# Optimization experiments

Hardware: AMD Instinct MI355X
Metric: run time of the kernel (lower is better)

## Reference

```python
"""Hybrid bidirectional encoder layer (Hymba-style parallel head groups), one shared weight set applied to two request groups.

Per layer (sandwich RMSNorm + adaLN shift/scale/gate from a per-sequence conditioning vector c):
  x <- x + 1/2 * gate1 * RMSNorm_post(SwiGLU_1(mod(RMSNorm_pre(x))))
  x <- x + gate2 * RMSNorm_post(W_out [PoolMixer(z_pool) | BiRWKV7(z_rwkv)]),  z = mod(RMSNorm_pre(x)) @ W_in
  x <- x + 1/2 * gate3 * RMSNorm_post(SwiGLU_2(mod(RMSNorm_pre(x))))
Inputs: x_prompt (BATCH, SEQ, D_MODEL), x_sample (DEC_BATCH, DEC_SEQ, D_MODEL),
        c_prompt (BATCH, D_MODEL), c_sample (DEC_BATCH, D_MODEL), weights with leading DEPTH axis.
Outputs: (y_prompt (BATCH, SEQ, D_MODEL), y_sample (DEC_BATCH, DEC_SEQ, D_MODEL)).
"""
import jax, jax.numpy as jnp
from jax import lax

D_MODEL = 1024
BATCH = 8
SEQ = 4096
DEPTH = 1
DEC_BATCH = 8
DEC_SEQ = 8192

D_POOL = D_MODEL // 2
D_RWKV = D_MODEL - D_POOL
POOL_WINDOWS = (2, 4, 8, 16)
N_POOL_GROUPS = len(POOL_WINDOWS)
POOL_GROUP = D_POOL // N_POOL_GROUPS
HEAD_DIM = 64
N_HEADS = D_RWKV // HEAD_DIM
R_DECAY = 64
R_AAA = 64
R_GATE = 160
N_DIR = 2
D_FF = 2816
P_RWKV = 3 * D_RWKV + N_DIR * R_DECAY + N_DIR * R_AAA + R_GATE
P_IN = D_POOL + P_RWKV
N_MOD = 9
RMS_EPS = 1e-6
GN_EPS = 64e-5
L2_EPS = 1e-12


def rmsnorm(x, g):
    x32 = x.astype(jnp.float32)
    y = x32 * lax.rsqrt(jnp.mean(x32 * x32, axis=-1, keepdims=True) + RMS_EPS) * g.astype(jnp.float32)
    return y.astype(x.dtype)


def modulate(h, shift, scale):
    return h * (1 + scale) + shift


def swiglu(h, w1, w3, w2):
    return (jax.nn.silu(h @ w1) * (h @ w3)) @ w2


def token_shift(z, mu):
    prev = jnp.pad(z[:, :-1], ((0, 0), (1, 0), (0, 0)))
    nxt = jnp.pad(z[:, 1:], ((0, 0), (0, 1), (0, 0)))
    return z + (0.5 * (prev + nxt) - z) * mu


def pool_mixer(z, pool_w, pool_scale):
    B, T, _ = z.shape
    z = z.astype(jnp.float32)
    cs = jnp.concatenate([jnp.zeros((B, 1, D_POOL), jnp.float32), jnp.cumsum(z, axis=1)], axis=1)
    t = jnp.arange(T)
    outs = []
    for gi, win in enumerate(POOL_WINDOWS):
        sl = slice(gi * POOL_GROUP, (gi + 1) * POOL_GROUP)
        lo = jnp.clip(t - win // 2, 0, T)
        hi = jnp.clip(t + win // 2, 0, T)
        csg = cs[..., sl]
        wsum = jnp.take(csg, hi, axis=1) - jnp.take(csg, lo, axis=1)
        count = (hi - lo).astype(jnp.float32)[None, :, None]
        outs.append(wsum / count - z[..., sl])
    p = jnp.stack(outs, axis=2)
    p = jnp.einsum('btgc,gcd->btgd', p, pool_w.astype(jnp.float32))
    return p.reshape(B, T, D_POOL) * pool_scale.astype(jnp.float32)


def wkv_scan(r, decay, k, v, kk, a, reverse):
    B, T, H, N = r.shape
    xs = tuple(jnp.moveaxis(t_, 1, 0) for t_ in (r, decay, k, v, -kk, kk * a))

    def step(S, inp):
        r_t, w_t, k_t, v_t, na_t, b_t = inp
        sa = jnp.einsum('bhvk,bhk->bhv', S, na_t)
        S = S * w_t[:, :, None, :] + sa[..., None] * b_t[:, :, None, :] + v_t[..., None] * k_t[:, :, None, :]
        y = jnp.einsum('bhvk,bhk->bhv', S, r_t)
        return S, y

    S0 = jnp.zeros((B, H, N, N), jnp.float32)
    _, y = lax.scan(step, S0, xs, reverse=reverse)
    return jnp.moveaxis(y, 0, 1)


def rwkv7_mixer(z, w0, w2, a0, a2, g2, k_k, k_a, r_k, lnx_g, lnx_b):
    B, T, _ = z.shape
    f32 = jnp.float32
    z = z.astype(f32)
    hd = lambda t_: t_.reshape(t_.shape[:-1] + (N_HEADS, HEAD_DIM))
    r = hd(z[..., 0:D_RWKV])
    k = hd(z[..., D_RWKV:2 * D_RWKV])
    v = hd(z[..., 2 * D_RWKV:3 * D_RWKV])
    o = 3 * D_RWKV
    zw = (z[..., o:o + R_DECAY], z[..., o + R_DECAY:o + 2 * R_DECAY])
    o += 2 * R_DECAY
    za = (z[..., o:o + R_AAA], z[..., o + R_AAA:o + 2 * R_AAA])
    o += 2 * R_AAA
    zg = z[..., o:o + R_GATE]
    kkh = hd(k_k.astype(f32))
    kah = hd(k_a.astype(f32))
    rkh = hd(r_k.astype(f32))
    kk = k * kkh
    kk = kk / jnp.maximum(jnp.sqrt(jnp.sum(kk * kk, axis=-1, keepdims=True)), L2_EPS)
    ys = []
    bonus = []
    for d in range(N_DIR):
        w_log = -jax.nn.softplus(-(w0[d].astype(f32) + jnp.tanh(zw[d]) @ w2[d].astype(f32))) - 0.5
        decay = hd(jnp.exp(-jnp.exp(w_log)))
        a = hd(jax.nn.sigmoid(a0[d].astype(f32) + za[d] @ a2[d].astype(f32)))
        k_d = k * (1 + (a - 1) * kah)
        ys.append(wkv_scan(r, decay, k_d, v, kk, a, reverse=(d == 1)))
        bonus.append(jnp.sum(r * k_d * rkh, axis=-1, keepdims=True) * v)
    y = ys[0] + ys[1]
    mean = jnp.mean(y, axis=-1, keepdims=True)
    var = jnp.mean(jnp.square(y - mean), axis=-1, keepdims=True)
    y = (y - mean) * lax.rsqrt(var + GN_EPS) * hd(lnx_g.astype(f32)) + hd(lnx_b.astype(f32))
    g = jax.nn.sigmoid(zg) @ g2.astype(f32)
    return (y + bonus[0] + bonus[1]).reshape(B, T, D_RWKV) * g


def encoder_layer(x, c, ada_w, ada_b, n1_pre, n1_post, f1_w1, f1_w3, f1_w2,
                  nm_pre, nm_post, w_in, shift_mu, pool_w, pool_scale,
                  w0, w2, a0, a2, g2, k_k, k_a, r_k, lnx_g, lnx_b, w_out,
                  n2_pre, n2_post, f2_w1, f2_w3, f2_w2):
    B = x.shape[0]
    mod = (jax.nn.silu(c) @ ada_w + ada_b).reshape(B, N_MOD, D_MODEL)[:, :, None, :]
    h = modulate(rmsnorm(x, n1_pre), mod[:, 0], mod[:, 1])
    x = x + 0.5 * mod[:, 2] * rmsnorm(swiglu(h, f1_w1, f1_w3, f1_w2), n1_post)
    h = modulate(rmsnorm(x, nm_pre), mod[:, 3], mod[:, 4])
    z = h @ w_in
    zp = z[..., :D_POOL]
    zr = token_shift(z[..., D_POOL:], shift_mu)
    m = jnp.concatenate([pool_mixer(zp, pool_w, pool_scale),
                         rwkv7_mixer(zr, w0, w2, a0, a2, g2, k_k, k_a, r_k, lnx_g, lnx_b)], axis=-1)
    m = m.astype(x.dtype) @ w_out
    x = x + mod[:, 5] * rmsnorm(m, nm_post)
    h = modulate(rmsnorm(x, n2_pre), mod[:, 6], mod[:, 7])
    x = x + 0.5 * mod[:, 8] * rmsnorm(swiglu(h, f2_w1, f2_w3, f2_w2), n2_post)
    return x


def encoder_trunk(x, c, params):
    for i in range(DEPTH):
        x = encoder_layer(x, c, *[p[i] for p in params])
    return x


def setup_inputs(seed: int = 0) -> dict:
    key = jax.random.key(seed)
    ks = iter(jax.random.split(key, 48))
    f32 = jnp.float32
    nrm = lambda shape, scale: scale * jax.random.normal(next(ks), shape, f32)
    L, D, F = DEPTH, D_MODEL, D_FF
    return {
        "x_prompt": nrm((BATCH, SEQ, D), 1.0),
        "x_sample": nrm((DEC_BATCH, DEC_SEQ, D), 1.0),
        "c_prompt": nrm((BATCH, D), 1.0),
        "c_sample": nrm((DEC_BATCH, D), 1.0),
        "ada_w": nrm((L, D, N_MOD * D), 0.5 * D ** -0.5),
        "ada_b": nrm((L, N_MOD * D), 0.01),
        "n1_pre": 1.0 + nrm((L, D), 0.05),
        "n1_post": 1.0 + nrm((L, D), 0.05),
        "f1_w1": nrm((L, D, F), D ** -0.5),
        "f1_w3": nrm((L, D, F), D ** -0.5),
        "f1_w2": nrm((L, F, D), F ** -0.5),
        "nm_pre": 1.0 + nrm((L, D), 0.05),
        "nm_post": 1.0 + nrm((L, D), 0.05),
        "w_in": nrm((L, D, P_IN), D ** -0.5),
        "shift_mu": jax.random.uniform(next(ks), (L, P_RWKV), f32),
        "pool_w": nrm((L, N_POOL_GROUPS, POOL_GROUP, POOL_GROUP), POOL_GROUP ** -0.5),
        "pool_scale": 1.0 + nrm((L, D_POOL), 0.1),
        "w0": -1.0 + nrm((L, N_DIR, D_RWKV), 0.5),
        "w2": nrm((L, N_DIR, R_DECAY, D_RWKV), R_DECAY ** -0.5),
        "a0": nrm((L, N_DIR, D_RWKV), 0.5),
        "a2": nrm((L, N_DIR, R_AAA, D_RWKV), 0.5 * R_AAA ** -0.5),
        "g2": nrm((L, R_GATE, D_RWKV), R_GATE ** -0.5),
        "k_k": 0.85 + nrm((L, D_RWKV), 0.05),
        "k_a": 1.0 + nrm((L, D_RWKV), 0.05),
        "r_k": nrm((L, D_RWKV), 0.5),
        "lnx_g": 1.0 + nrm((L, D_RWKV), 0.05),
        "lnx_b": nrm((L, D_RWKV), 0.01),
        "w_out": nrm((L, D, D), D ** -0.5),
        "n2_pre": 1.0 + nrm((L, D), 0.05),
        "n2_post": 1.0 + nrm((L, D), 0.05),
        "f2_w1": nrm((L, D, F), D ** -0.5),
        "f2_w3": nrm((L, D, F), D ** -0.5),
        "f2_w2": nrm((L, F, D), F ** -0.5),
    }


def reference(x_prompt, x_sample, c_prompt, c_sample, ada_w, ada_b, n1_pre, n1_post, f1_w1, f1_w3, f1_w2,
              nm_pre, nm_post, w_in, shift_mu, pool_w, pool_scale,
              w0, w2, a0, a2, g2, k_k, k_a, r_k, lnx_g, lnx_b, w_out,
              n2_pre, n2_post, f2_w1, f2_w3, f2_w2):
    params = (ada_w, ada_b, n1_pre, n1_post, f1_w1, f1_w3, f1_w2,
              nm_pre, nm_post, w_in, shift_mu, pool_w, pool_scale,
              w0, w2, a0, a2, g2, k_k, k_a, r_k, lnx_g, lnx_b, w_out,
              n2_pre, n2_post, f2_w1, f2_w3, f2_w2)
    y_prompt = encoder_trunk(x_prompt, c_prompt, params)
    y_sample = encoder_trunk(x_sample, c_sample, params)
    return (y_prompt, y_sample)
```

## Files before the change

### kernel.hip

```cpp
#include <hip/hip_runtime.h>
#include <hip/hip_cooperative_groups.h>
#include <cstdio>
namespace cg = cooperative_groups;

#ifndef ONE_LAUNCH
#define ONE_LAUNCH 1
#endif

typedef unsigned short bf16_t;
typedef short bf16x8 __attribute__((ext_vector_type(8)));
typedef float f32x4 __attribute__((ext_vector_type(4)));
typedef float f32x2 __attribute__((ext_vector_type(2)));
#define LAS __attribute__((address_space(3)))

constexpr int D = 1024, FF = 2816, NTOK = 98304, NPROMPT = 32768, ZLD = 2560, PINW = 2464;
constexpr int NTHR = 512;
constexpr int SMEM_BYTES = 162304;

struct Params {
  const float *x_prompt, *x_sample, *c_prompt, *c_sample, *ada_w, *ada_b, *n1_pre, *n1_post, *f1_w1, *f1_w3, *f1_w2,
      *nm_pre, *nm_post, *w_in, *shift_mu, *pool_w, *pool_scale, *w0, *w2, *a0, *a2, *g2, *k_k, *k_a, *r_k, *lnx_g, *lnx_b,
      *w_out, *n2_pre, *n2_post, *f2_w1, *f2_w3, *f2_w2;
  float* out;
  char* ws;
};
#define PREF const __attribute__((address_space(4))) Params&
constexpr size_t al256(size_t b) { return (b + 255) & ~(size_t)255; }
constexpr size_t OFF_W13A = 0;
constexpr size_t OFF_W13B = OFF_W13A + al256((size_t)2 * FF * D * 2);
constexpr size_t OFF_W2A = OFF_W13B + al256((size_t)2 * FF * D * 2);
constexpr size_t OFF_W2B = OFF_W2A + al256((size_t)D * FF * 2);
constexpr size_t OFF_WINT = OFF_W2B + al256((size_t)D * FF * 2);
constexpr size_t OFF_WOUTT = OFF_WINT + al256((size_t)ZLD * D * 2);
constexpr size_t OFF_MOD = OFF_WOUTT + al256((size_t)D * D * 2);
constexpr size_t OFF_SBON = OFF_MOD + al256((size_t)16 * 9216 * 4);
constexpr size_t OFF_RH = OFF_SBON + al256((size_t)NTOK * 16 * 4);
constexpr size_t OFF_RY = OFF_RH + al256((size_t)NTOK * D * 2);
constexpr size_t OFF_RU = OFF_RY + al256((size_t)NTOK * D * 2);
constexpr size_t OFF_ALORA = OFF_RU + al256((size_t)NTOK * FF * 2);
constexpr size_t WS_NEED = OFF_ALORA + al256((size_t)NTOK * 256 * 2);
#define P_W13A ((bf16_t*)(p.ws + OFF_W13A))
#define P_W13B ((bf16_t*)(p.ws + OFF_W13B))
#define P_W2A ((bf16_t*)(p.ws + OFF_W2A))
#define P_W2B ((bf16_t*)(p.ws + OFF_W2B))
#define P_WINT ((bf16_t*)(p.ws + OFF_WINT))
#define P_WOUTT ((bf16_t*)(p.ws + OFF_WOUTT))
#define P_MOD ((float*)(p.ws + OFF_MOD))
#define P_SBON ((float*)(p.ws + OFF_SBON))
#define P_RH ((bf16_t*)(p.ws + OFF_RH))
#define P_RY ((bf16_t*)(p.ws + OFF_RY))
#define P_RU ((bf16_t*)(p.ws + OFF_RU))
#define P_ALORA ((bf16_t*)(p.ws + OFF_ALORA))

typedef __bf16 bf16x2_t __attribute__((ext_vector_type(2)));
__device__ __forceinline__ unsigned cvt_pk_bf16(float lo, float hi) {
  f32x2 v = {lo, hi};
  bf16x2_t b = __builtin_convertvector(v, bf16x2_t);
  return __builtin_bit_cast(unsigned, b);
}
__device__ __forceinline__ float bf_lo(unsigned u) { return __uint_as_float(u << 16); }
__device__ __forceinline__ float bf_hi(unsigned u) { return __uint_as_float(u & 0xffff0000u); }
__device__ __forceinline__ float bf2f(bf16_t b) { return __uint_as_float(((unsigned)b) << 16); }
__device__ __forceinline__ void unpack8(uint4 v, float* o) {
  o[0] = bf_lo(v.x); o[1] = bf_hi(v.x); o[2] = bf_lo(v.y); o[3] = bf_hi(v.y);
  o[4] = bf_lo(v.z); o[5] = bf_hi(v.z); o[6] = bf_lo(v.w); o[7] = bf_hi(v.w);
}
__device__ __forceinline__ uint4 pack8(const float* o) {
  uint4 v; v.x = cvt_pk_bf16(o[0], o[1]); v.y = cvt_pk_bf16(o[2], o[3]); v.z = cvt_pk_bf16(o[4], o[5]); v.w = cvt_pk_bf16(o[6], o[7]);
  return v;
}
__device__ __forceinline__ float sigmoidf_(float x) { return __builtin_amdgcn_rcpf(1.f + __expf(-x)); }
template <int CTRL> __device__ __forceinline__ float dpp_f(float x) {
  return __int_as_float(__builtin_amdgcn_update_dpp(0, __float_as_int(x), CTRL, 0xf, 0xf, false));
}
__device__ __forceinline__ float row16_sum(float x) {
  x += dpp_f<0x128>(x); x += dpp_f<0x124>(x); x += dpp_f<0x122>(x); x += dpp_f<0x121>(x);
  return x;
}
template <class T> __device__ __forceinline__ T sel(bool c, T a, T b) { return c ? a : b; }
__device__ __forceinline__ int opaque_tid_w(int wid) {
  int l;
  asm volatile("v_mbcnt_lo_u32_b32 %0, -1, 0\n\tv_mbcnt_hi_u32_b32 %0, -1, %0" : "=v"(l));
  return wid * 64 + l;
}
#define opaque_tid() opaque_tid_w(wid_u)
__device__ __forceinline__ float wave_sum(float v) {
  v = row16_sum(v);
  const float a = __int_as_float(__builtin_amdgcn_readlane(__float_as_int(v), 0)), b = __int_as_float(__builtin_amdgcn_readlane(__float_as_int(v), 16));
  const float c = __int_as_float(__builtin_amdgcn_readlane(__float_as_int(v), 32)), d = __int_as_float(__builtin_amdgcn_readlane(__float_as_int(v), 48));
  return (a + b) + (c + d);
}
__device__ __forceinline__ float quad_sum(float x) { x += dpp_f<0xB1>(x); x += dpp_f<0x4E>(x); return x; }
__device__ __forceinline__ int seq_start(int s) { return s < 8 ? s * 4096 : NPROMPT + (s - 8) * 8192; }
__device__ __forceinline__ void row_seq(int row, int& s, int& t, int& T) {
  if (row < NPROMPT) { s = row >> 12; t = row & 4095; T = 4096; }
  else { int r = row - NPROMPT; s = 8 + (r >> 13); t = r & 8191; T = 8192; }
}

__device__ __forceinline__ void tr_tile(const float* __restrict__ src, int ldsrc, int k0, int n0, int nvalid, bf16_t* __restrict__ dst, int ldd,
                        int kdst0, int mode, float* sm, const int tid) {
#pragma unroll
  for (int i = 0; i < 2; ++i) {
    const int r = (tid >> 4) + 32 * i, c = (tid & 15) * 4;
    float4 v = make_float4(0.f, 0.f, 0.f, 0.f);
    if (n0 + c < nvalid) v = *(const float4*)(src + (size_t)(k0 + r) * ldsrc + n0 + c);
    float* d = sm + r * 65 + c;
    d[0] = v.x; d[1] = v.y; d[2] = v.z; d[3] = v.w;
  }
  __syncthreads();
  {
    const int n = tid >> 3, kc = (tid & 7) * 8;
    float o[8];
#pragma unroll
    for (int j = 0; j < 8; ++j) o[j] = sm[(kc + j) * 65 + n];
    int nn = n0 + n, drow;
    const int c32 = nn & 31, slot = 16 * ((c32 >> 2) & 1) + 4 * (c32 >> 3) + (c32 & 3);
    if (mode == 0) drow = (nn & ~31) + slot;
    else drow = 256 * (nn >> 7) + (mode == 2 ? 128 : 0) + ((nn & 127) & ~31) + slot;
    *(uint4*)(dst + (size_t)drow * ldd + kdst0 + k0 + kc) = pack8(o);
  }
  __syncthreads();
}

__device__ __forceinline__ void prep_phase(PREF p, char* smem, const int wid_u) {
  float* sm = (float*)smem;
  const int tid = opaque_tid();
  constexpr int N_MOD = 144, N_EFF = 128, N_W13 = 4 * 704, N_W2 = 2 * 704, N_WIN = 640, N_WOUT = 128;
  constexpr int TOTAL = N_MOD + N_EFF + N_W13 + N_W2 + N_WIN + N_WOUT;
  for (int item = blockIdx.x; item < TOTAL; item += gridDim.x) {
    int it = item;
    if (it < N_MOD) {
      const int j0 = it * 64;
      float* sc = sm;
      float* red = sm + 16384;
      for (int idx = tid; idx < 16384; idx += NTHR) {
        const int s = idx >> 10, k = idx & 1023;
        const float* cp_ = p.c_prompt; const float* cs_ = p.c_sample;
        const float c = s < 8 ? cp_[s * 1024 + k] : cs_[(s - 8) * 1024 + k];
        sc[idx] = c / (1.f + __expf(-c));
      }
      __syncthreads();
      const int col = tid & 63, kg = tid >> 6;
      float acc[16];
#pragma unroll
      for (int s = 0; s < 16; ++s) acc[s] = 0.f;
      for (int k = kg * 128; k < kg * 128 + 128; ++k) {
        const float w = p.ada_w[(size_t)k * 9216 + j0 + col];
#pragma unroll
        for (int s = 0; s < 16; ++s) acc[s] += sc[s * 1024 + k] * w;
      }
#pragma unroll
      for (int s = 0; s < 16; ++s) red[(kg * 16 + s) * 64 + col] = acc[s];
      __syncthreads();
      for (int o = tid; o < 1024; o += NTHR) {
        const int s = o >> 6, c2 = o & 63;
        float v = p.ada_b[j0 + c2];
#pragma unroll
        for (int g = 0; g < 8; ++g) v += red[(g * 16 + s) * 64 + c2];
        P_MOD[s * 9216 + j0 + c2] = v;
      }
      __syncthreads();
      continue;
    }
    it -= N_MOD;
    if (it < N_EFF) {
      const int g = it >> 5, itile = (it >> 4) & 1, ntile = it & 15;
      float* As = sm;
      float* Bs = sm + 64 * 129;
      for (int idx = tid; idx < 64 * 128; idx += NTHR) {
        const int i = idx >> 7, j = idx & 127;
        As[i * 129 + j] = p.pool_w[((size_t)g * 128 + itile * 64 + i) * 128 + j] * p.pool_scale[g * 128 + j];
      }
      for (int idx = tid; idx < 128 * 64; idx += NTHR) {
        const int j = idx >> 6, nn = idx & 63;
        Bs[j * 65 + nn] = p.w_out[(size_t)(g * 128 + j) * 1024 + ntile * 64 + nn];
      }
      __syncthreads();
      const int i = tid >> 3, nn0 = (tid & 7) * 8;
      float acc[8];
#pragma unroll
      for (int q = 0; q < 8; ++q) acc[q] = 0.f;
      for (int j = 0; j < 128; ++j) {
        const float a = As[i * 129 + j];
#pragma unroll
        for (int q = 0; q < 8; ++q) acc[q] += a * Bs[j * 65 + nn0 + q];
      }
#pragma unroll
      for (int q = 0; q < 8; ++q)
      {
        const int nn = ntile * 64 + nn0 + q, c32 = nn & 31, slot = 16 * ((c32 >> 2) & 1) + 4 * (c32 >> 3) + (c32 & 3);
        P_WOUTT[(size_t)((nn & ~31) + slot) * 1024 + g * 128 + itile * 64 + i] = (bf16_t)(cvt_pk_bf16(acc[q], 0.f) & 0xffff);
      }
      __syncthreads();
      continue;
    }
    it -= N_EFF;
    if (it < N_W13) {
      const int which = it / 704, r = it % 704;
      const int kt = r / 44, ntl = r % 44;
      const float* src = sel(which < 2, sel(which == 0, p.f1_w1, p.f1_w3), sel(which == 2, p.f2_w1, p.f2_w3));
      bf16_t* dst = sel(which < 2, P_W13A, P_W13B);
      tr_tile(src, FF, kt * 64, ntl * 64, FF, dst, D, 0, (which & 1) ? 2 : 1, sm, tid);
      continue;
    }
    it -= N_W13;
    if (it < N_W2) {
      const int which = it / 704, r = it % 704;
      const int kt = r / 16, ntl = r % 16;
      tr_tile(sel(which != 0, p.f2_w2, p.f1_w2), D, kt * 64, ntl * 64, D, sel(which != 0, P_W2B, P_W2A), FF, 0, 0, sm, tid);
      continue;
    }
    it -= N_W2;
    if (it < N_WIN) {
      const int kt = it / 40, ntl = it % 40;
      tr_tile(p.w_in, PINW, kt * 64, ntl * 64, PINW, P_WINT, D, 0, 0, sm, tid);
      continue;
    }
    it -= N_WIN;
    {
      const int kt = it / 16, ntl = it % 16;
      tr_tile(p.w_out + (size_t)512 * 1024, D, kt * 64, ntl * 64, D, P_WOUTT, D, 512, 0, sm, tid);
    }
  }
}

template <int MODE>
__device__ __forceinline__ void row_phase(const float* __restrict__ xp, const float* __restrict__ xs, float* __restrict__ xout,
                          const bf16_t* __restrict__ y, bf16_t* __restrict__ h, const float* __restrict__ mod,
                          const float* __restrict__ npost, const float* __restrict__ npre, int gate_idx, float cgate, int shift_idx, const int wid_u) {
  const int tid_ = opaque_tid();
  const int lane = tid_ & 63;
  const int gw = blockIdx.x * 8 + (tid_ >> 6), GW = gridDim.x * 8;
  for (int chunk = gw; chunk < NTOK / 16; chunk += GW) {
    const int row0 = chunk * 16;
    int s, t, T;
    row_seq(row0, s, t, T);
    const float* md = mod + s * 9216;
    f32x4 Am[4], Bm[4], Gm[4];
#pragma unroll
    for (int i = 0; i < 4; ++i) {
      const int c = i * 256 + lane * 4;
      if (MODE != 2) {
        f32x4 np = *(const f32x4*)(npre + c), sc = *(const f32x4*)(md + (shift_idx + 1) * 1024 + c);
        Am[i] = np * (sc + 1.f);
        Bm[i] = *(const f32x4*)(md + shift_idx * 1024 + c);
      }
      if (MODE != 0) {
        f32x4 g = *(const f32x4*)(md + gate_idx * 1024 + c), po = *(const f32x4*)(npost + c);
        Gm[i] = g * po * cgate;
      }
    }
    for (int r = 0; r < 16; ++r) {
      const int row = row0 + r;
      const float* xr = (row < NPROMPT) ? xp + (size_t)row * D : xs + (size_t)(row - NPROMPT) * D;
      f32x4 xv[4];
#pragma unroll
      for (int i = 0; i < 4; ++i) xv[i] = *(const f32x4*)(xr + i * 256 + lane * 4);
      if (MODE != 0) {
        f32x4 yv[4];
        float ss = 0.f;
#pragma unroll
        for (int i = 0; i < 4; ++i) {
          uint2 u = *(const uint2*)(y + (size_t)row * D + i * 256 + lane * 4);
          yv[i] = (f32x4){bf_lo(u.x), bf_hi(u.x), bf_lo(u.y), bf_hi(u.y)};
          ss += yv[i][0] * yv[i][0] + yv[i][1] * yv[i][1] + yv[i][2] * yv[i][2] + yv[i][3] * yv[i][3];
        }
        ss = wave_sum(ss);
        const float rs = rsqrtf(ss * (1.f / 1024.f) + 1e-6f);
#pragma unroll
        for (int i = 0; i < 4; ++i) {
          xv[i] = xv[i] + Gm[i] * yv[i] * rs;
          *(f32x4*)(xout + (size_t)row * D + i * 256 + lane * 4) = xv[i];
        }
      }
      if (MODE != 2) {
        float ss = 0.f;
#pragma unroll
        for (int i = 0; i < 4; ++i) ss += xv[i][0] * xv[i][0] + xv[i][1] * xv[i][1] + xv[i][2] * xv[i][2] + xv[i][3] * xv[i][3];
        ss = wave_sum(ss);
        const float rs = rsqrtf(ss * (1.f / 1024.f) + 1e-6f);
#pragma unroll
        for (int i = 0; i < 4; ++i) {
          f32x4 hv = xv[i] * rs * Am[i] + Bm[i];
          uint2 u; u.x = cvt_pk_bf16(hv[0], hv[1]); u.y = cvt_pk_bf16(hv[2], hv[3]);
          *(uint2*)(h + (size_t)row * D + i * 256 + lane * 4) = u;
        }
      }
    }
  }
}

constexpr int BM = 256, BK = 64, HALF = 128, NXCD = 8, WGM = 8, HT = HALF * BK;
__device__ __forceinline__ int lds_byte(int r, int c) {
  int st = (r >> 4) * 2 + (c >> 5), rr = r & 15, cc = c & 31, ob = rr * 64 + cc * 2;
  return st * 1024 + (ob ^ (((ob >> 9) & 1) << 5));
}
__device__ __forceinline__ void stage_rc(int b, int& R, int& C) {
  int st = b / 1024, sb = b % 1024, swz = sb ^ (((sb >> 9) & 1) << 5);
  R = (st >> 1) * 16 + swz / 64; C = (st & 1) * 32 + (swz % 64) / 2;
}

__device__ __forceinline__ bool gemm_unit(int i, int nM, int nN, int nwg, int& pm, int& pn) {
  const long L = (long)i * gridDim.x + blockIdx.x;
  if (L >= nwg) return false;
  int wgid = (int)L;
  { int q = nwg / NXCD, r = nwg % NXCD, xcd = wgid % NXCD, off = wgid / NXCD;
    wgid = (xcd < r ? xcd * (q + 1) : r * (q + 1) + (xcd - r) * q) + off; }
  const int nig = WGM * nN, gid = wgid / nig, fm = gid * WGM, gsz = min(nM - fm, WGM);
  pm = fm + ((wgid % nig) % gsz); pn = (wgid % nig) / gsz;
  return true;
}

__device__ __forceinline__ void gemm_phase(const bf16_t* __restrict__ A, const bf16_t* __restrict__ Bt, bf16_t* __restrict__ C, int M, int N, int K,
                                           int ldc, const int EPI, char* smem, const int wid_u) {
  const int nM = M / BM, nN = N / BM, nwg = nM * nN;
  const int tid = opaque_tid();
  LAS bf16_t* shm = (LAS bf16_t*)smem;
#define SA(b, h) (shm + ((b) * 2 + (h)) * HT)
#define SB(b, h) (shm + (4 + (b) * 2 + (h)) * HT)
#define STG(P, GB) do { const char* _gb = (GB); \
    _Pragma("unroll") for (int _i = 0; _i < 2; ++_i) { \
      __builtin_amdgcn_global_load_lds((const unsigned*)(_gb + voff[_i]), \
        (LAS unsigned*)((LAS char*)(P) + ldsw + _i * 8192), 16, 0, 0); } } while (0)
#define LDA(dst, b, h) _Pragma("unroll") for (int m = 0; m < 4; ++m) _Pragma("unroll") for (int k = 0; k < 2; ++k) \
    dst[m][k] = *(const LAS bf16x8*)((LAS char*)SA(b, h) + aoff + m * 2048 + k * 1024)
#define LDB(dst, b, h) _Pragma("unroll") for (int n = 0; n < 2; ++n) _Pragma("unroll") for (int k = 0; k < 2; ++k) \
    dst[n][k] = *(const LAS bf16x8*)((LAS char*)SB(b, h) + boff + n * 2048 + k * 1024)
#define MMA(ai, bj, At_, Bt_) do { __builtin_amdgcn_s_setprio(1); \
    _Pragma("unroll") for (int m = 0; m < 4; ++m) _Pragma("unroll") for (int n = 0; n < 2; ++n) _Pragma("unroll") for (int k = 0; k < 2; ++k) \
      acc[ai][bj][m][n] = __builtin_amdgcn_mfma_f32_16x16x32_bf16(Bt_[n][k], At_[m][k], acc[ai][bj][m][n], 0, 0, 0); \
    __builtin_amdgcn_s_setprio(0); } while (0)
#define WAIT_V(n) asm volatile("s_waitcnt vmcnt(" #n ")" ::: "memory")
#define WAIT_L(n) asm volatile("s_waitcnt lgkmcnt(" #n ")" ::: "memory")
#define BAR __builtin_amdgcn_s_barrier()
#define SCHED __builtin_amdgcn_sched_barrier(0)
  const int wid = __builtin_amdgcn_readfirstlane(tid >> 6), lane = tid & 63, wr = wid >> 2, wc = wid & 3, fr = lane & 15, fq = lane >> 4;
  const int aoff = lds_byte(wr * 64 + fr, fq * 8), boff = lds_byte(wc * 32 + fr, fq * 8);
  unsigned voff[2];
  const int ldsw = wid * 1024;
#pragma unroll
  for (int _i = 0; _i < 2; ++_i) { int _r, _c; stage_rc(tid * 16 + _i * 8192, _r, _c); voff[_i] = (unsigned)(_r * K + _c) * 2u; }
  const int nt = K / BK;
  const size_t kstep = (size_t)BK * 2, hstep = (size_t)HALF * K * 2, tstep = 2 * hstep;
// ... 385 lines not shown
              *(f32x4*)(stepbuf + 1 * SV + j * 64 + cq * 16 + q * 4) = (f32x4){kd[q * 4], kd[q * 4 + 1], kd[q * 4 + 2], kd[q * 4 + 3]};
            }
          }
        } else {
          shift16(ra, cst + 3 * 64 + cq * 16, cst + 1 * 64 + cq * 16, v16);
#pragma unroll
          for (int q = 0; q < 4; ++q) *(f32x4*)(stepbuf + 2 * SV + j * 64 + cq * 16 + q * 4) = (f32x4){v16[q * 4], v16[q * 4 + 1], v16[q * 4 + 2], v16[q * 4 + 3]};
          shift16(rb, cst + 4 * 64 + cq * 16, cst + 8 * 64 + cq * 16, v16);
#pragma unroll
          for (int q = 0; q < 4; ++q) *(f32x4*)(stepbuf + 5 * SV + j * 64 + cq * 16 + q * 4) = (f32x4){v16[q * 4], v16[q * 4 + 1], v16[q * 4 + 2], v16[q * 4 + 3]};
        }
      }
      if (c > 0) {
        const int ip = (c - 1) * 32 + hn * 16 + fr, tp = d ? T - 1 - ip : ip;
        *(uint2*)(yout + (size_t)(r0seq + tp) * 512 + h * 64 + mt * 16 + fq * 4) = y_def;
        if (role == 2 && cq == 0) { const int is_ = (c - 1) * 32 + th * 16 + tl, tg = d ? T - 1 - is_ : is_; P_SBON[((size_t)(r0seq + tg) * 8 + h) * 2 + d] = sb_def; }
      }
      if (role < 3 && c + 1 < nch) {
        const int is2 = (c + 1) * 32 + th * 16 + tl;
        const int t2 = d ? T - 1 - is2 : is2;
        const int row2 = r0seq + t2;
        if (role == 2) load_raw16(ra, z, row2, t2, T, colA);
        if (role >= 1) load_raw16(rb, z, row2, t2, T, colB);
        if (role < 2) {
          const int is3 = (c + 1) * 32 + th * 16 + fr, t3 = d ? T - 1 - is3 : is3;
          const bf16_t* ap = P_ALORA + (unsigned)((r0seq + t3) * 256 + alo);
          ra.c0 = *(const uint4*)ap; ra.c1 = *(const uint4*)(ap + 32);
        }
      }
      lds_barrier();
      {
        const int k = lane, seg = wave;
        const float* sw = stepbuf + 0 * SV + k;
        const float P15 = sw[15 * 64];
        const float hiF = seg >= 4 ? P15 : 1.f;
        float P[5];
        P[0] = seg == 0 ? 1.f : sw[(4 * seg - 1) * 64] * (seg > 4 ? P15 : 1.f);
#pragma unroll
        for (int i = 0; i < 4; ++i) P[i + 1] = sw[(4 * seg + i) * 64] * hiF;
        const float PL = sw[31 * 64] * P15;
        if (role == 2) {
          const int j = th * 16 + tl;
          float bs = 0.f;
#pragma unroll
          for (int q = 0; q < 16; ++q) bs += stepbuf[2 * SV + j * 64 + cq * 16 + q] * stepbuf[1 * SV + j * 64 + cq * 16 + q] * cst[7 * 64 + cq * 16 + q];
          bs = quad_sum(bs);
          sb_def = bs;
        }
        f32x4 bb, kb, at, vv;
#pragma unroll
        for (int i = 0; i < 4; ++i) {
          const int t = 4 * seg + i;
          const float inv = __builtin_amdgcn_rcpf(P[i + 1]);
          const float a_ = P[i] * stepbuf[3 * SV + t * 64 + k];
          const float rraw = stepbuf[2 * SV + t * 64 + k], kraw = stepbuf[1 * SV + t * 64 + k];
          const float r_ = P[i + 1] * rraw;
          const float b_ = stepbuf[4 * SV + t * 64 + k] * inv;
          const float k_ = kraw * inv;

          At[t * 72 + k] = (bf16_t)(cvt_pk_bf16(a_, 0.f) & 0xffff);
          Rt[t * 72 + k] = (bf16_t)(cvt_pk_bf16(r_, 0.f) & 0xffff);
          Bt[t * 72 + k] = (bf16_t)(cvt_pk_bf16(b_, 0.f) & 0xffff);
          Kt[t * 72 + k] = (bf16_t)(cvt_pk_bf16(k_, 0.f) & 0xffff);
          bb[i] = b_ * PL; kb[i] = k_ * PL; at[i] = a_;
          vv[i] = stepbuf[5 * SV + t * 64 + k];
        }
        *(uint2*)(Bb + k * 40 + 4 * seg) = pack4(bb);
        *(uint2*)(Kb + k * 40 + 4 * seg) = pack4(kb);
        *(uint2*)(VT + k * 40 + 4 * seg) = pack4(vv);
        *(uint2*)(AtTb + k * 40 + 4 * seg) = pack4(at);
        if (seg == 0) PLs[k] = PL;
      }
      lds_barrier();
      {
        const int mat = wave >> 1, mts = wave & 1;
        const bf16_t* As = (mat & 1) ? Kt : Bt;
        const bf16_t* Bs = (mat & 2) ? Rt : At;
        f32x4 acc[2] = {};
#pragma unroll
        for (int ks = 0; ks < 2; ++ks) {
          const bf16x8 a = ldfrag(As, 72, mts * 16, ks * 32, fr, fq);
#pragma unroll
          for (int nt = 0; nt < 2; ++nt) acc[nt] = MFMA16(a, ldfrag(Bs, 72, nt * 16, ks * 32, fr, fq), acc[nt]);
        }
#pragma unroll
        for (int nt = 0; nt < 2; ++nt) {
          const int tcol = nt * 16 + fr;
          f32x4 v = acc[nt];
#pragma unroll
          for (int jj = 0; jj < 4; ++jj) {
            const int srow = mts * 16 + fq * 4 + jj;
            const bool keep = (mat & 2) ? (srow <= tcol) : (srow < tcol);
            v[jj] = keep ? v[jj] : 0.f;
          }
          if (mat == 0) {
#pragma unroll
            for (int jj = 0; jj < 4; ++jj) Nab[(mts * 16 + fq * 4 + jj) * 32 + tcol] = v[jj];
          } else {
            bf16_t* dst = mat == 1 ? NakT : mat == 2 ? NbrT : NkrT;
            *(uint2*)(dst + tcol * 40 + mts * 16 + fq * 4) = pack4(v);
          }
        }
      }
      lds_barrier();
      if (wave == 0) {
        const int irow = lane >> 1, hb = lane & 1, blk = lane >> 5, il = irow & 15;
        float x[8];
#pragma unroll
        for (int i = 0; i < 8; ++i) x[i] = (hb * 8 + i == il) ? 1.f : 0.f;
        const float* nb = Nab + (blk * 16) * 32 + blk * 16 + hb * 8;
        solve16<0>(x, nb);
#pragma unroll
        for (int i = 0; i < 8; ++i) TT[(blk * 16 + hb * 8 + i) * 40 + blk * 16 + il] = (bf16_t)(cvt_pk_bf16(x[i], 0.f) & 0xffff);
        if (blk == 0) *(uint4*)(T11b + il * 40 + hb * 8) = pack8(x);
        __builtin_amdgcn_wave_barrier();
        const f32x4 zero = {0.f, 0.f, 0.f, 0.f};
        bf16x8 zf;
#pragma unroll
        for (int i = 0; i < 8; ++i) zf[i] = 0;
        bf16x8 n12 = zf, t22 = zf, t11 = zf;
        if (fq < 2) {
          float o[8];
          const f32x4 n0 = *(const f32x4*)(Nab + fr * 32 + 16 + fq * 8), n1 = *(const f32x4*)(Nab + fr * 32 + 16 + fq * 8 + 4);
          o[0] = n0[0]; o[1] = n0[1]; o[2] = n0[2]; o[3] = n0[3]; o[4] = n1[0]; o[5] = n1[1]; o[6] = n1[2]; o[7] = n1[3];
          uint4 u = pack8(o);
          n12 = *reinterpret_cast<bf16x8*>(&u);
          t22 = *reinterpret_cast<const bf16x8*>(TT + (16 + fr) * 40 + 16 + fq * 8);
          t11 = *reinterpret_cast<const bf16x8*>(T11b + fr * 40 + fq * 8);
        }
        const f32x4 m1 = MFMA16(n12, t22, zero);
        *(uint2*)(M1T + fr * 40 + fq * 4) = pack4(m1);
        __builtin_amdgcn_wave_barrier();
        bf16x8 m1f = zf;
        if (fq < 2) m1f = *reinterpret_cast<const bf16x8*>(M1T + fr * 40 + fq * 8);
        const f32x4 t12 = MFMA16(t11, m1f, zero);
        *(uint2*)(TT + (16 + fr) * 40 + fq * 4) = pack4(t12);
      } else if (wave == 1) {
        unsigned z0;
        asm volatile("v_mov_b32 %0, 0" : "=v"(z0));
        *(uint2*)(TT + (lane >> 2) * 40 + 16 + (lane & 3) * 4) = make_uint2(z0, z0);
      } else if (wave < 6) {
        const int vtile = wave - 2;
        const bf16x8 vf = ldfrag(VT, 40, vtile * 16, 0, fr, fq);
        const f32x4 zero = {0.f, 0.f, 0.f, 0.f};
#pragma unroll
        for (int tt = 0; tt < 2; ++tt) {
          const f32x4 acc = MFMA16(ldfrag(NakT, 40, tt * 16, 0, fr, fq), vf, zero);
          *(uint2*)(VNb + (vtile * 16 + fr) * 40 + tt * 16 + fq * 4) = pack4(acc);
        }
      }
      lds_barrier();
      {
        const int tt = wave & 1, rt = wave >> 1;
        const f32x4 zero = {0.f, 0.f, 0.f, 0.f};
        const bf16x8 tf = ldfrag(TT, 40, tt * 16, 0, fr, fq);
        const f32x4 zacc = MFMA16(tf, ldfrag(VNb, 40, rt * 16, 0, fr, fq), zero);
        const f32x4 wacc = MFMA16(tf, ldfrag(AtTb, 40, rt * 16, 0, fr, fq), zero);
        *(uint2*)(Zb + (rt * 16 + fr) * 40 + tt * 16 + fq * 4) = pack4(zacc);
        *(uint2*)(Wb + (rt * 16 + fr) * 40 + tt * 16 + fq * 4) = pack4(wacc);
      }
      lds_barrier();
      f32x4 yacc = {0.f, 0.f, 0.f, 0.f};
      {
        const float pl0 = PLs[nt0 * 16 + fr], pl1 = PLs[nt1 * 16 + fr];
        Sa = Sa * pl0; Sb = Sb * pl1;
        const bf16x8 zf = ldfrag(Zb, 40, mt * 16, 0, fr, fq), vf = ldfrag(VT, 40, mt * 16, 0, fr, fq), wf = ldfrag(Wb, 40, mt * 16, 0, fr, fq);
        const bf16x8 bb0 = ldfrag(Bb, 40, nt0 * 16, 0, fr, fq), bb1 = ldfrag(Bb, 40, nt1 * 16, 0, fr, fq);
        const bf16x8 kb0 = ldfrag(Kb, 40, nt0 * 16, 0, fr, fq), kb1 = ldfrag(Kb, 40, nt1 * 16, 0, fr, fq);
        const bf16x8 nbr = ldfrag(NbrT, 40, hn * 16, 0, fr, fq), nkr = ldfrag(NkrT, 40, hn * 16, 0, fr, fq);
        Sa = MFMA16(zf, bb0, Sa); Sa = MFMA16(vf, kb0, Sa);
        Sb = MFMA16(zf, bb1, Sb); Sb = MFMA16(vf, kb1, Sb);
        yacc = MFMA16(zf, nbr, yacc); yacc = MFMA16(vf, nkr, yacc);
        const f32x4 zero = {0.f, 0.f, 0.f, 0.f};
        const f32x4 g0 = MFMA16(wf, bb0, zero), g1 = MFMA16(wf, bb1, zero);
        f32x4 ry = MFMA16(wf, nbr, zero);
        *(uint2*)(GT + (nt0 * 16 + fr) * 72 + mt * 16 + fq * 4) = pack4(g0);
        *(uint2*)(GT + (nt1 * 16 + fr) * 72 + mt * 16 + fq * 4) = pack4(g1);
        const uint2 rr = *(const uint2*)(Rt + (hn * 16 + fr) * 72 + mt * 16 + fq * 4);
        ry[0] += bf_lo(rr.x); ry[1] += bf_hi(rr.x); ry[2] += bf_lo(rr.y); ry[3] += bf_hi(rr.y);
        *(uint2*)(RyT + (hn * 16 + fr) * 72 + mt * 16 + fq * 4) = pack4(ry);
      }
      lds_barrier();
      {
        const bf16_t* Scur = Sbf + (c & 1) * 64 * 72;
        bf16_t* Snext = Sbf + ((c + 1) & 1) * 64 * 72;
#pragma unroll
        for (int ks = 0; ks < 2; ++ks) {
          const bf16x8 af = ldfrag(Scur, 72, mt * 16, ks * 32, fr, fq);
          Sa = MFMA16(af, ldfrag(GT, 72, nt0 * 16, ks * 32, fr, fq), Sa);
          Sb = MFMA16(af, ldfrag(GT, 72, nt1 * 16, ks * 32, fr, fq), Sb);
          yacc = MFMA16(af, ldfrag(RyT, 72, hn * 16, ks * 32, fr, fq), yacc);
        }
        y_def = pack4(yacc);
#pragma unroll
        for (int jj = 0; jj < 4; ++jj) {
          Snext[(mt * 16 + fq * 4 + jj) * 72 + nt0 * 16 + fr] = (bf16_t)(cvt_pk_bf16(Sa[jj], 0.f) & 0xffff);
          Snext[(mt * 16 + fq * 4 + jj) * 72 + nt1 * 16 + fr] = (bf16_t)(cvt_pk_bf16(Sb[jj], 0.f) & 0xffff);
        }
      }
      lds_barrier();
    }
    {
      const int ip = (nch - 1) * 32 + hn * 16 + fr, tp = d ? T - 1 - ip : ip;
      *(uint2*)(yout + (size_t)(r0seq + tp) * 512 + h * 64 + mt * 16 + fq * 4) = y_def;
      if (role == 2 && cq == 0) { const int is_ = (nch - 1) * 32 + th * 16 + tl, tg = d ? T - 1 - is_ : is_; P_SBON[((size_t)(r0seq + tg) * 8 + h) * 2 + d] = sb_def; }
    }
  }
  if (item >= 128) {
    const int nb = gridDim.x - 128;
    for (int tile = item - 128; tile < NTOK / 32; tile += nb) pool_tile(z, P_RH, tile, tid);
  }
}

__device__ __forceinline__ void post_phase(PREF p, char* smem, const int wid_u) {
  bf16_t* Ag = (bf16_t*)smem;
  bf16_t* vt = (bf16_t*)(smem + 12800);
  float* ys = (float*)(smem + 12800 + 33280);
  const bf16_t* z = P_RU;
  const bf16_t* yf = P_RY;
  const bf16_t* ybk = P_RY + (size_t)NTOK * 512;
  bf16_t* mo = P_RH;
  const int tid = opaque_tid(), w = tid >> 6, lane = tid & 63, fr = lane & 15, fq = lane >> 4;
  bf16x8 Bg[4][6];
#pragma unroll
  for (int nt = 0; nt < 4; ++nt)
#pragma unroll
    for (int ks = 0; ks < 6; ++ks) {
      float o[8];
#pragma unroll
      for (int q = 0; q < 8; ++q) { const int k = ks * 32 + fq * 8 + q; o[q] = k < 160 ? p.g2[(size_t)k * 512 + w * 64 + nt * 16 + fr] : 0.f; }
      uint4 u = pack8(o);
      Bg[nt][ks] = *reinterpret_cast<bf16x8*>(&u);
    }
  float lng[4], lnb[4];
#pragma unroll
  for (int nt = 0; nt < 4; ++nt) { lng[nt] = p.lnx_g[w * 64 + nt * 16 + fr]; lnb[nt] = p.lnx_b[w * 64 + nt * 16 + fr]; }

  for (int tile = blockIdx.x; tile < NTOK / 32; tile += gridDim.x) {
    const int row0 = tile * 32;
    int s, t0, T;
    row_seq(row0, s, t0, T);
    for (int idx = tid; idx < 32 * 24; idx += NTHR) {
      const int tok = idx / 24, oc = idx % 24;
      float o[8];
      if (oc < 20) {
        load_shift8(z, row0 + tok, t0 + tok, T, 2304 + oc * 8, p.shift_mu, o);
#pragma unroll
        for (int q = 0; q < 8; ++q) o[q] = sigmoidf_(o[q]);
      } else {
#pragma unroll
        for (int q = 0; q < 8; ++q) o[q] = 0.f;
      }
      *(uint4*)(Ag + tok * 200 + oc * 8) = pack8(o);
    }
    for (int idx = tid; idx < 32 * 64; idx += NTHR) {
      const int tok = idx >> 6, oc = idx & 63, row = row0 + tok, t = t0 + tok;
      float o[8];
      load_shift8(z, row, t, T, 1536 + oc * 8, p.shift_mu, o);
      *(uint4*)(vt + tok * 520 + oc * 8) = pack8(o);
      float a[8], b[8];
      unpack8(*(const uint4*)(yf + (size_t)row * 512 + oc * 8), a);
      unpack8(*(const uint4*)(ybk + (size_t)row * 512 + oc * 8), b);
      *(f32x4*)(ys + tok * 516 + oc * 8) = (f32x4){a[0] + b[0], a[1] + b[1], a[2] + b[2], a[3] + b[3]};
      *(f32x4*)(ys + tok * 516 + oc * 8 + 4) = (f32x4){a[4] + b[4], a[5] + b[5], a[6] + b[6], a[7] + b[7]};
    }
    __syncthreads();
    f32x4 acc[2][4] = {};
#pragma unroll
    for (int ks = 0; ks < 6; ++ks) {
      bf16x8 a[2];
#pragma unroll
      for (int mt = 0; mt < 2; ++mt) a[mt] = *reinterpret_cast<const bf16x8*>(Ag + (mt * 16 + fr) * 200 + ks * 32 + fq * 8);
#pragma unroll
      for (int mt = 0; mt < 2; ++mt)
#pragma unroll
        for (int nt = 0; nt < 4; ++nt) acc[mt][nt] = __builtin_amdgcn_mfma_f32_16x16x32_bf16(a[mt], Bg[nt][ks], acc[mt][nt], 0, 0, 0);
    }
#pragma unroll
    for (int mt = 0; mt < 2; ++mt)
#pragma unroll
      for (int jj = 0; jj < 4; ++jj) {
        const int tok = mt * 16 + fq * 4 + jj, row = row0 + tok;
        float yv[4], sm_ = 0.f;
#pragma unroll
        for (int nt = 0; nt < 4; ++nt) { yv[nt] = ys[tok * 516 + w * 64 + nt * 16 + fr]; sm_ += yv[nt]; }
        const float mean = row16_sum(sm_) * (1.f / 64.f);
        float vs = 0.f;
#pragma unroll
        for (int nt = 0; nt < 4; ++nt) { yv[nt] -= mean; vs += yv[nt] * yv[nt]; }
        const float rs = rsqrtf(row16_sum(vs) * (1.f / 64.f) + 64e-5f);
        const float2 sb2 = *(const float2*)(P_SBON + ((size_t)row * 8 + w) * 2);
        const float sbs = sb2.x + sb2.y;
#pragma unroll
        for (int nt = 0; nt < 4; ++nt) {
          const float vv = bf2f(vt[tok * 520 + w * 64 + nt * 16 + fr]);
          const float o = (yv[nt] * rs * lng[nt] + lnb[nt] + sbs * vv) * acc[mt][nt][jj];
          mo[(size_t)row * D + 512 + w * 64 + nt * 16 + fr] = (bf16_t)(cvt_pk_bf16(o, 0.f) & 0xffff);
        }
      }
    __syncthreads();
  }
}

constexpr int NPHASE = 14;
__device__ __forceinline__ void do_phase(PREF p, int ph, char* smem, const int wid_u) {
  if (ph == 0) prep_phase(p, smem, wid_u);
  else if (ph == 1) row_phase<0>(p.x_prompt, p.x_sample, nullptr, nullptr, P_RH, P_MOD, nullptr, p.n1_pre, 0, 0.f, 0, wid_u);
  else if (ph == 4 || ph == 10) {
    const bool f = ph == 4;
    float* outp = p.out;
    row_phase<1>(sel(f, p.x_prompt, (const float*)outp), sel(f, p.x_sample, (const float*)(outp + (size_t)NPROMPT * D)), outp, P_RY, P_RH, P_MOD,
                 sel(f, p.n1_post, p.nm_post), sel(f, p.nm_pre, p.n2_pre), f ? 2 : 5, f ? 0.5f : 1.0f, f ? 3 : 6, wid_u);
  }
  else if (ph == 13) row_phase<2>(p.out, p.out + (size_t)NPROMPT * D, p.out, P_RY, nullptr, P_MOD, p.n2_post, nullptr, 8, 0.5f, 0, wid_u);
  else if (ph == 6) lora_prep_phase(p, wid_u);
  else if (ph == 7) scan_phase(p, smem, wid_u);
  else if (ph == 8) post_phase(p, smem, wid_u);
  else {
    const bf16_t *A, *Bt; bf16_t* C; int N, K, ldc, epi;
    if (ph == 2 || ph == 11) { A = P_RH; Bt = sel(ph == 2, P_W13A, P_W13B); C = P_RU; N = 2 * FF; K = D; ldc = FF; epi = 1; }
    else if (ph == 3 || ph == 12) { A = P_RU; Bt = sel(ph == 3, P_W2A, P_W2B); C = P_RY; N = D; K = FF; ldc = D; epi = 0; }
    else if (ph == 5) { A = P_RH; Bt = P_WINT; C = P_RU; N = ZLD; K = D; ldc = ZLD; epi = 0; }
    else { A = P_RH; Bt = P_WOUTT; C = P_RY; N = D; K = D; ldc = D; epi = 0; }
    gemm_phase(A, Bt, C, NTOK, N, K, ldc, epi, smem, wid_u);
  }
}

extern __shared__ __attribute__((aligned(16))) char dyn_smem[];

__global__ void __launch_bounds__(NTHR, 2) mega_kernel(Params p) {
  cg::grid_group grid = cg::this_grid();
  const int wid_u = __builtin_amdgcn_readfirstlane(threadIdx.x >> 6);
  typedef const __attribute__((address_space(4))) Params* KP;
  const KP kp0 = (KP)__builtin_amdgcn_kernarg_segment_ptr();
#pragma unroll 1
  for (int ph = 0; ph < NPHASE; ++ph) {
    KP kp = kp0;
    asm volatile("" : "+s"(kp));
    do_phase(*kp, ph, dyn_smem, wid_u);
#ifdef PROBE_REPEAT
    if (ph == PROBE_REPEAT) { grid.sync(); do_phase(*kp, ph, dyn_smem, wid_u); }
#endif
    if (ph + 1 < NPHASE) grid.sync();
  }
}

__global__ void __launch_bounds__(NTHR, 2) phase_kernel(Params p, int ph) {
  const int wid_u = __builtin_amdgcn_readfirstlane(threadIdx.x >> 6);
  do_phase(*(const __attribute__((address_space(4))) Params*)__builtin_amdgcn_kernarg_segment_ptr(), ph, dyn_smem, wid_u);
}

extern "C" void kernel_launch(void* const* d_in, const int* in_sizes, int n_in, void* d_out, int out_size, void* d_ws, size_t ws_size,
                              hipStream_t stream) {
  Params p{};
  const float** f = (const float**)&p;
  for (int i = 0; i < 33; ++i) f[i] = (const float*)d_in[i];
  p.out = (float*)d_out;
  p.ws = (char*)d_ws;
  if (WS_NEED > ws_size) { fprintf(stderr, "workspace too small: need %zu have %zu\n", (size_t)WS_NEED, ws_size); return; }

#if ONE_LAUNCH
  static int grid_blocks = 0;
  if (!grid_blocks) {
    int dev = 0, cus = 0, per_cu = 0;
    (void)hipGetDevice(&dev);
    (void)hipDeviceGetAttribute(&cus, hipDeviceAttributeMultiprocessorCount, dev);
    (void)hipFuncSetAttribute((const void*)mega_kernel, hipFuncAttributeMaxDynamicSharedMemorySize, SMEM_BYTES);
    (void)hipOccupancyMaxActiveBlocksPerMultiprocessor(&per_cu, mega_kernel, NTHR, SMEM_BYTES);
    if (per_cu < 1) per_cu = 1;
    grid_blocks = cus * per_cu;
  }
  void* args[] = {&p};
  hipError_t e = hipLaunchCooperativeKernel((const void*)mega_kernel, dim3(grid_blocks), dim3(NTHR), args, SMEM_BYTES, stream);
  if (e != hipSuccess) fprintf(stderr, "cooperative launch failed: %s (grid %d)\n", hipGetErrorString(e), grid_blocks);
#else
  static bool attr = false;
  if (!attr) { (void)hipFuncSetAttribute((const void*)phase_kernel, hipFuncAttributeMaxDynamicSharedMemorySize, SMEM_BYTES); attr = true; }
  for (int ph = 0; ph < NPHASE; ++ph) phase_kernel<<<256, NTHR, SMEM_BYTES, stream>>>(p, ph);
#endif
}
```

Measured before the change: 6.416 ms.

## Replace grid.sync with hierarchical per-XCD atomic barrier between phases

Swaps the cooperative-groups grid barrier for a custom two-level barrier. Blocks first count arrivals per XCD, and one leader per XCD then arrives at a top-level counter, with generation counters, sleep-spin waits and a timeout escape. The aim is to cut the cost of the thirteen grid-wide syncs by keeping most atomic traffic within each XCD. It adds a memset launch, workspace for the counters and a small LDS slot, and it risks correctness if the counts or the spin timeout behave wrongly.

```diff
diff --git a/kernel.hip b/kernel.hip
--- a/kernel.hip
+++ b/kernel.hip
@@ -15,7 +15,7 @@
 
 constexpr int D = 1024, FF = 2816, NTOK = 98304, NPROMPT = 32768, ZLD = 2560, PINW = 2464;
 constexpr int NTHR = 512;
-constexpr int SMEM_BYTES = 162304;
+constexpr int SMEM_BYTES = 162320;
 
 struct Params {
   const float *x_prompt, *x_sample, *c_prompt, *c_sample, *ada_w, *ada_b, *n1_pre, *n1_post, *f1_w1, *f1_w3, *f1_w2,
@@ -38,7 +38,8 @@
 constexpr size_t OFF_RY = OFF_RH + al256((size_t)NTOK * D * 2);
 constexpr size_t OFF_RU = OFF_RY + al256((size_t)NTOK * D * 2);
 constexpr size_t OFF_ALORA = OFF_RU + al256((size_t)NTOK * FF * 2);
-constexpr size_t WS_NEED = OFF_ALORA + al256((size_t)NTOK * 256 * 2);
+constexpr size_t OFF_BAR = OFF_ALORA + al256((size_t)NTOK * 256 * 2);
+constexpr size_t WS_NEED = OFF_BAR + 16384;
 #define P_W13A ((bf16_t*)(p.ws + OFF_W13A))
 #define P_W13B ((bf16_t*)(p.ws + OFF_W13B))
 #define P_W2A ((bf16_t*)(p.ws + OFF_W2A))
@@ -1030,6 +1031,63 @@
   }
 }
 
+#define XB_TMO      128
+#define XB_XCNT(j)  (256  + 64 * (j))
+#define XB_XSUB(j)  (1280 + 64 * (j))
+#define XB_XGEN(j)  (2304 + 64 * (j))
+#define XB_TOP      3328
+#define XB_TOPGEN   3392
+#define XCD_BAR_WORDS 3456
+#define XB_SPIN_CAP (1u << 22)
+__device__ __forceinline__ unsigned xb_ld(unsigned* p)              { return __hip_atomic_load(p, __ATOMIC_RELAXED, __HIP_MEMORY_SCOPE_AGENT); }
+__device__ __forceinline__ unsigned xb_add(unsigned* p, unsigned v) { return __hip_atomic_fetch_add(p, v, __ATOMIC_RELAXED, __HIP_MEMORY_SCOPE_AGENT); }
+__device__ __forceinline__ unsigned xb_xcc_id() { return (unsigned)__builtin_amdgcn_s_getreg((3 << 11) | 20) & 0xFu; }
+#define XB_SPIN(cond, bar) do { unsigned _sp = 0; while (cond) { __builtin_amdgcn_s_sleep(1); \
+    if ((++_sp & 255u) == 0u) { if (xb_ld(&(bar)[XB_TMO])) break; if (_sp > XB_SPIN_CAP) { atomicAdd(&(bar)[XB_TMO], 1u); break; } } } } while (0)
+struct XcdBarrier { unsigned* bar; unsigned x; volatile LAS unsigned* st; };
+__device__ __forceinline__ void xcd_barrier_complete(unsigned* bar, unsigned x, unsigned& nloc, unsigned& nx) {
+  const unsigned G = gridDim.x * gridDim.y * gridDim.z;
+  unsigned sum, cnt, mine, sp = 0u;
+  for (;;) {
+    sum = 0u; cnt = 0u; mine = 0u;
+#pragma unroll
+    for (unsigned j = 0; j < 16; ++j) { const unsigned c = xb_ld(&bar[XB_XCNT(j)]); sum += c; cnt += (c > 0u) ? 1u : 0u; mine = (j == x) ? c : mine; }
+    if (sum == G) break;
+    __builtin_amdgcn_s_sleep(1);
+    if ((++sp & 255u) == 0u) { if (xb_ld(&bar[XB_TMO])) break; if (sp > XB_SPIN_CAP) { atomicAdd(&bar[XB_TMO], 1u); break; } }
+  }
+  nloc = mine > 0u ? mine : 1u; nx = cnt > 0u ? cnt : 1u;
+}
+__device__ __forceinline__ void xcd_barrier(PREF p, volatile LAS unsigned* st_, const int wid_u) {
+  asm volatile("s_waitcnt vmcnt(0)" ::: "memory");
+  __syncthreads();
+  if (opaque_tid() == 0) {
+    XcdBarrier b; b.bar = (unsigned*)(p.ws + OFF_BAR); b.x = xb_xcc_id(); b.st = st_;
+    unsigned* bar = b.bar;
+    __builtin_amdgcn_s_waitcnt(0);
+    unsigned nloc = b.st[0], nx = b.st[1];
+    if (nloc == 0u) { xcd_barrier_complete(bar, b.x, nloc, nx); b.st[0] = nloc; b.st[1] = nx; }
+    const unsigned old = xb_add(&bar[XB_XSUB(b.x)], 1u);
+    const unsigned gen = old / nloc;
+    if (old + 1u == (gen + 1u) * nloc) {
+      __builtin_amdgcn_fence(__ATOMIC_RELEASE, "agent");
+      asm volatile("s_waitcnt vmcnt(0)" ::: "memory");
+      const unsigned og = xb_add(&bar[XB_TOP], 1u);
+      const unsigned tg = og / nx;
+      if (og + 1u == (tg + 1u) * nx) xb_add(&bar[XB_TOPGEN], 1u);
+      else XB_SPIN(xb_ld(&bar[XB_TOPGEN]) == tg, bar);
+      __builtin_amdgcn_fence(__ATOMIC_ACQUIRE, "agent");
+      xb_add(&bar[XB_XGEN(b.x)], 1u);
+      asm volatile("s_waitcnt vmcnt(0)" ::: "memory");
+    } else {
+      XB_SPIN(xb_ld(&bar[XB_XGEN(b.x)]) == gen, bar);
+      __builtin_amdgcn_fence(__ATOMIC_ACQUIRE, "agent");
+      asm volatile("s_waitcnt vmcnt(0)" ::: "memory");
+    }
+  }
+  __syncthreads();
+}
+
 constexpr int NPHASE = 14;
 __device__ __forceinline__ void do_phase(PREF p, int ph, char* smem, const int wid_u) {
   if (ph == 0) prep_phase(p, smem, wid_u);
@@ -1061,6 +1119,10 @@
   const int wid_u = __builtin_amdgcn_readfirstlane(threadIdx.x >> 6);
   typedef const __attribute__((address_space(4))) Params* KP;
   const KP kp0 = (KP)__builtin_amdgcn_kernarg_segment_ptr();
+  volatile LAS unsigned* st = (volatile LAS unsigned*)((LAS char*)dyn_smem + (SMEM_BYTES - 16));
+  if (threadIdx.x < 2) st[threadIdx.x] = 0u;
+  __syncthreads();
+  if (threadIdx.x == 0) (void)xb_add(&((unsigned*)(kp0->ws + OFF_BAR))[XB_XCNT(xb_xcc_id())], 1u);
 #pragma unroll 1
   for (int ph = 0; ph < NPHASE; ++ph) {
     KP kp = kp0;
@@ -1069,7 +1131,8 @@
 #ifdef PROBE_REPEAT
     if (ph == PROBE_REPEAT) { grid.sync(); do_phase(*kp, ph, dyn_smem, wid_u); }
 #endif
-    if (ph + 1 < NPHASE) grid.sync();
+    if (ph == 0) grid.sync();
+    else if (ph + 1 < NPHASE) xcd_barrier(*kp, (volatile LAS unsigned*)((LAS char*)dyn_smem + (SMEM_BYTES - 16)), wid_u);
   }
 }
 
@@ -1098,6 +1161,7 @@
     if (per_cu < 1) per_cu = 1;
     grid_blocks = cus * per_cu;
   }
+  (void)hipMemsetAsync(p.ws + OFF_BAR, 0, XCD_BAR_WORDS * sizeof(unsigned), stream);
   void* args[] = {&p};
   hipError_t e = hipLaunchCooperativeKernel((const void*)mega_kernel, dim3(grid_blocks), dim3(NTHR), args, SMEM_BYTES, stream);
   if (e != hipSuccess) fprintf(stderr, "cooperative launch failed: %s (grid %d)\n", hipGetErrorString(e), grid_blocks);
```

Measured after the change: 6.205 ms. 1.03x faster.
